# Kernel tuning notes

Measured on AMD Instinct MI355X. Metric: run time of the kernel, lower is better.

Reference implementation:

```python
import jax
import jax.numpy as jnp
from jax import lax
import numpy as np


D_MODEL = 1024
BATCH = 4
SEQ = 4096
DEPTH = 2

HEAD_DIM = 64
GROUP_HEADS = 4
GROUP_WIDTH = GROUP_HEADS * HEAD_DIM
N_GROUPS = 4
D_MIX = N_GROUPS * GROUP_WIDTH
ROPE_THETA = 500000.0
EPS = 1e-6
Q_BLOCK = 128
N_MEM = 256
XA_HEADS = 4
XA_WIDTH = XA_HEADS * HEAD_DIM
HG_CHUNK = 64
DSA_LATENT = 128
IDX_HEADS = 8
IDX_DIM = 32
DSA_TOPK_MAX = 256
CMP_BLOCK = 32
CMP_STRIDE = 16
CMP_HIDDEN = 256
SLC_BLOCK = 64
SLC_TOPN = 16
WINDOW = 512
ML_CHUNK = 64
CONV_WIDTH = 4
D_FF = -(-8 * D_MODEL // (3 * 256)) * 256

HG_SPLITS = (GROUP_WIDTH,) * 4
DSA_SPLITS = (GROUP_WIDTH, DSA_LATENT, IDX_HEADS * IDX_DIM, IDX_DIM, IDX_HEADS)
NSA_SPLITS = (GROUP_WIDTH,) + (HEAD_DIM,) * 6 + (3 * GROUP_HEADS,)
ML_SPLITS = (2 * GROUP_WIDTH, GROUP_WIDTH, GROUP_WIDTH, GROUP_HEADS, GROUP_HEADS)
GROUP_COLS = (sum(HG_SPLITS), sum(DSA_SPLITS), sum(NSA_SPLITS), sum(ML_SPLITS))
IN_COLS = sum(GROUP_COLS)


F32 = jnp.float32


def split_cols(t, sizes):
    return jnp.split(t, [int(s) for s in np.cumsum(sizes)[:-1]], axis=-1)


def split_heads(t, n):
    return t.reshape(t.shape[:-1] + (n, t.shape[-1] // n))


def rms_norm(t, g):
    t32 = t.astype(F32)
    y = t32 * lax.rsqrt(jnp.mean(t32 * t32, axis=-1, keepdims=True) + EPS)
    return (y * g.astype(F32)).astype(t.dtype)


def partial_rope(t, pos):
    d = t.shape[-1]
    rd = d // 4
    half = rd // 2
    inv = ROPE_THETA ** (-jnp.arange(half, dtype=F32) * 2.0 / rd)
    ang = pos.astype(F32)[:, None] * inv[None, :]
    cos = jnp.cos(ang)[:, None, :].astype(t.dtype)
    sin = jnp.sin(ang)[:, None, :].astype(t.dtype)
    x1, x2 = t[..., :half], t[..., half:rd]
    return jnp.concatenate([x1 * cos - x2 * sin, x2 * cos + x1 * sin, t[..., rd:]], axis=-1)


def masked_softmax(s, mask):
    s = jnp.where(mask, s.astype(F32), -jnp.inf)
    m = jnp.max(s, axis=-1, keepdims=True)
    m = jnp.where(jnp.isfinite(m), m, 0.0)
    e = jnp.exp(s - m)
    den = jnp.sum(e, axis=-1, keepdims=True)
    return e / jnp.where(den > 0, den, 1.0)


def gather_rows(table, idx):
    return jax.vmap(lambda tb, ix: tb[ix])(table, idx)


def causal_conv(t, w, b):
    y = lax.conv_general_dilated(t, w[:, None, :].astype(t.dtype), window_strides=(1,),
                                 padding=[(CONV_WIDTH - 1, 0)],
                                 dimension_numbers=('NWC', 'WIO', 'NWC'),
                                 feature_group_count=t.shape[-1])
    return y + b.astype(t.dtype)


def to_chunks(t, c):
    b_, l_, h_ = t.shape[:3]
    t = t.reshape((b_, l_ // c, c, h_) + t.shape[3:])
    return jnp.moveaxis(t, (1, 3), (0, 2))


def from_chunks(t):
    t = jnp.moveaxis(t, (0, 2), (1, 3))
    return t.reshape((t.shape[0], t.shape[1] * t.shape[2], t.shape[3]) + t.shape[4:])


def unblock(o):
    o = jnp.moveaxis(o, 0, 1)
    return o.reshape((o.shape[0], o.shape[1] * o.shape[2]) + o.shape[3:])


def hgrn2_mixer(cols, lb, o_gain):
    b_, l_ = cols.shape[:2]
    q, f, i, g = split_cols(cols, HG_SPLITS)
    q = split_heads(jax.nn.silu(q), GROUP_HEADS).astype(F32) * HEAD_DIM ** -0.5
    forget = lb + (1.0 - lb) * jax.nn.sigmoid(f.astype(F32))
    k = split_heads(1.0 - forget, GROUP_HEADS)
    logf = split_heads(jnp.log(forget), GROUP_HEADS)
    v = split_heads(i, GROUP_HEADS).astype(F32)
    tri = jnp.tril(jnp.ones((HG_CHUNK, HG_CHUNK), bool))[:, :, None]

    def step(state, inp):
        qc, kc, vc, gc = inp
        bcum = jnp.cumsum(gc, axis=2)
        o_inter = jnp.einsum('bhtk,bhkv->bhtv', qc * jnp.exp(bcum), state)
        diff = bcum[:, :, :, None, :] - bcum[:, :, None, :, :]
        decay = jnp.exp(jnp.where(tri, diff, -jnp.inf))
        attn = jnp.einsum('bhtk,bhsk,bhtsk->bhts', qc, kc, decay)
        out = o_inter + jnp.einsum('bhts,bhsv->bhtv', attn, vc)
        b_last = bcum[:, :, -1:, :]
        state = (jnp.exp(b_last[:, :, 0, :])[..., None] * state
                 + jnp.einsum('bhsk,bhsv->bhkv', kc * jnp.exp(b_last - bcum), vc))
        return state, out

    s0 = jnp.zeros((b_, GROUP_HEADS, HEAD_DIM, HEAD_DIM), F32)
    xs = (to_chunks(q, HG_CHUNK), to_chunks(k, HG_CHUNK), to_chunks(v, HG_CHUNK), to_chunks(logf, HG_CHUNK))
    _, o = lax.scan(step, s0, xs)
    o = rms_norm(from_chunks(o), o_gain).astype(cols.dtype)
    o = o * jax.nn.silu(split_heads(g, GROUP_HEADS))
    return o.reshape(b_, l_, GROUP_WIDTH)


def dsa_mixer(cols, pos, kv_gain, w_uk, w_uv, q_gain, k_gain, idxk_gain):
    b_, l_ = cols.shape[:2]
    q, ckv, iq, ik, iw = split_cols(cols, DSA_SPLITS)
    q = partial_rope(rms_norm(split_heads(q, GROUP_HEADS), q_gain), pos)
    ckv = rms_norm(ckv, kv_gain)
    k = partial_rope(rms_norm(ckv @ w_uk, k_gain)[:, :, None, :], pos)[:, :, 0]
    v = ckv @ w_uv
    iq = partial_rope(split_heads(iq, IDX_HEADS), pos)
    ik = partial_rope(rms_norm(ik, idxk_gain)[:, :, None, :], pos)[:, :, 0]
    iw = iw * (IDX_HEADS ** -0.5 * IDX_DIM ** -0.5)
    topk = min(DSA_TOPK_MAX, l_ // 4)
    key_pos = jnp.arange(l_)

    def block(bi):
        t0 = bi * Q_BLOCK
        qpos = t0 + jnp.arange(Q_BLOCK)
        qb = lax.dynamic_slice_in_dim(q, t0, Q_BLOCK, axis=1)
        iqb = lax.dynamic_slice_in_dim(iq, t0, Q_BLOCK, axis=1)
        iwb = lax.dynamic_slice_in_dim(iw, t0, Q_BLOCK, axis=1)
        rel = jax.nn.relu(jnp.einsum('bthd,bsd->bhts', iqb, ik))
        score = jnp.einsum('bhts,bth->bts', rel, iwb).astype(F32)
        causal = key_pos[None, :] <= qpos[:, None]
        score = jnp.where(causal[None], score, -jnp.inf)
        _, idx = lax.top_k(score, topk)
        k_sel = gather_rows(k, idx)
        v_sel = gather_rows(v, idx)
        s = jnp.einsum('bthd,btkd->bhtk', qb, k_sel) * HEAD_DIM ** -0.5
        p = masked_softmax(s, (idx <= qpos[None, :, None])[:, None]).astype(v.dtype)
        return jnp.einsum('bhtk,btkd->bthd', p, v_sel)

    o = unblock(lax.map(block, jnp.arange(l_ // Q_BLOCK)))
    return o.reshape(b_, l_, GROUP_WIDTH)


def nsa_mixer(cols, pos, pos_k, pos_v, k_w1, k_w2, v_w1, v_w2, q_gain, k_gains):
    b_, l_ = cols.shape[:2]
    scale = HEAD_DIM ** -0.5
    q, kc, vc, ks, vs, kw, vw, gates = split_cols(cols, NSA_SPLITS)
    q = rms_norm(split_heads(q, GROUP_HEADS), q_gain)
    q_rot = partial_rope(q, pos)
    gates = jax.nn.sigmoid(gates.reshape(b_, l_, 3, GROUP_HEADS, 1))

    n_cmp = (l_ - CMP_BLOCK) // CMP_STRIDE + 1
    cmp_idx = np.arange(n_cmp)[:, None] * CMP_STRIDE + np.arange(CMP_BLOCK)[None, :]

    def compress(t, pe, w1, w2):
        blk = (t[:, cmp_idx] + pe).reshape(b_, n_cmp, CMP_BLOCK * HEAD_DIM)
        return jax.nn.relu(blk @ w1) @ w2

    k_cmp = rms_norm(compress(kc, pos_k, k_w1, k_w2), k_gains[0])
    v_cmp = compress(vc, pos_v, v_w1, v_w2)
    cmp_vis = cmp_idx[:, -1][None, :] <= np.arange(l_)[:, None]
    p_cmp = masked_softmax(jnp.einsum('bthd,bjd->bhtj', q, k_cmp) * scale, cmp_vis)
    o_cmp = jnp.einsum('bhtj,bjd->bthd', p_cmp.astype(v_cmp.dtype), v_cmp)

    n_slc = l_ // SLC_BLOCK
    n_sel = min(SLC_TOPN, n_slc)
    st_c = np.arange(n_cmp) * CMP_STRIDE
    st_s = np.arange(n_slc) * SLC_BLOCK
    overlap = ((st_c[:, None] < st_s[None, :] + SLC_BLOCK)
               & (st_c[:, None] + CMP_BLOCK > st_s[None, :])).astype(np.float32)
    imp = jnp.einsum('bhtj,jn->btn', p_cmp, overlap)
    cur = np.arange(l_)[:, None] // SLC_BLOCK
    blk_id = np.arange(n_slc)[None, :]
    forced = (blk_id == 0) | (blk_id == cur) | (blk_id == cur - 1)
    imp = jnp.where(forced, jnp.inf, jnp.where(blk_id > cur, -jnp.inf, imp))
    _, sel = lax.top_k(imp, n_sel)

    k_s = partial_rope(rms_norm(ks, k_gains[1])[:, :, None], pos)[:, :, 0]
    k_blocks = k_s.reshape(b_, n_slc, SLC_BLOCK, HEAD_DIM)
    v_blocks = vs.reshape(b_, n_slc, SLC_BLOCK, HEAD_DIM)
    k_w = partial_rope(rms_norm(kw, k_gains[2])[:, :, None], pos)[:, :, 0]
    k_pad = jnp.pad(k_w, ((0, 0), (WINDOW, 0), (0, 0)))
    v_pad = jnp.pad(vw, ((0, 0), (WINDOW, 0), (0, 0)))

    def block(bi):
        t0 = bi * Q_BLOCK
        qpos = t0 + jnp.arange(Q_BLOCK)
        qb = lax.dynamic_slice_in_dim(q_rot, t0, Q_BLOCK, axis=1)
        sb = lax.dynamic_slice_in_dim(sel, t0, Q_BLOCK, axis=1)
        kb = gather_rows(k_blocks, sb)
        vb = gather_rows(v_blocks, sb)
        kpos = sb[..., None] * SLC_BLOCK + jnp.arange(SLC_BLOCK)
        s = jnp.einsum('bthd,btnsd->bhtns', qb, kb) * scale
        valid = (kpos <= qpos[None, :, None, None])[:, None]
        p = masked_softmax(s.reshape(b_, GROUP_HEADS, Q_BLOCK, n_sel * SLC_BLOCK),
                           valid.reshape(b_, 1, Q_BLOCK, n_sel * SLC_BLOCK))
        p = p.reshape(b_, GROUP_HEADS, Q_BLOCK, n_sel, SLC_BLOCK).astype(vb.dtype)
        o_slc = jnp.einsum('bhtns,btnsd->bthd', p, vb)
        kwb = lax.dynamic_slice_in_dim(k_pad, t0, WINDOW + Q_BLOCK, axis=1)
        vwb = lax.dynamic_slice_in_dim(v_pad, t0, WINDOW + Q_BLOCK, axis=1)
        wpos = t0 - WINDOW + jnp.arange(WINDOW + Q_BLOCK)
        dist = qpos[:, None] - wpos[None, :]
        wvalid = (dist >= 0) & (dist < WINDOW) & (wpos[None, :] >= 0)
        sw = jnp.einsum('bthd,bsd->bhts', qb, kwb) * scale
        pw = masked_softmax(sw, wvalid[None, None]).astype(vwb.dtype)
        o_swa = jnp.einsum('bhts,bsd->bthd', pw, vwb)
        return o_slc, o_swa

    o_slc, o_swa = lax.map(block, jnp.arange(l_ // Q_BLOCK))
    o = gates[:, :, 0] * o_cmp + gates[:, :, 1] * unblock(o_slc) + gates[:, :, 2] * unblock(o_swa)
    return o.reshape(b_, l_, GROUP_WIDTH)


def mlstm_mixer(cols, conv_w, conv_b, i_bias, f_bias, o_gain):
    b_, l_ = cols.shape[:2]
    qk, v, og, ig, fg = split_cols(cols, ML_SPLITS)
# ... rest of the reference not shown
```

## Files before the change

kernel.hip:

```cpp
#include <hip/hip_runtime.h>
#include <hip/hip_bf16.h>
#include <hip/hip_cooperative_groups.h>
#include <cstdio>
namespace cg = cooperative_groups;

#define DI __device__ __forceinline__
typedef unsigned short u16;
typedef unsigned long long u64;
typedef __attribute__((ext_vector_type(8))) short bf16x8;
typedef __attribute__((ext_vector_type(4))) short s16x4;
typedef __attribute__((ext_vector_type(16))) float f32x16;
typedef __attribute__((ext_vector_type(2))) float f32x2;
typedef __attribute__((ext_vector_type(4))) unsigned u32x4;
typedef __attribute__((ext_vector_type(4))) float f32x4v;
typedef __attribute__((ext_vector_type(2))) __bf16 bf16x2v;

constexpr int T_TOK = 16384, SEQL = 4096, NBATCH = 4, DM = 1024;
constexpr int NC = 3456;
constexpr int C_HGQ = 0, C_HGF = 256, C_HGI = 512, C_HGG = 768;
constexpr int C_DQ = 1024, C_CKV = 1280, C_IQ = 1408;
constexpr int C_NQ = 1664, C_KC = 1920, C_VC = 1984, C_KS = 2048, C_VS = 2112, C_KW = 2176, C_VW = 2240;
constexpr int C_MQ = 2304, C_MK = 2560, C_MV = 2816, C_MOG = 3072;
constexpr int C_IK = 3328, C_IW = 3360, C_GATES = 3368, C_IG = 3380, C_FG = 3384;
constexpr int IN_COLS = 3388, DFF = 2816;

constexpr size_t WO_IN = 0;
constexpr size_t WO_OUT = WO_IN + (size_t)NC * 1024;
constexpr size_t WO_Q = WO_OUT + 1024 * 1024;
constexpr size_t WO_KV = WO_Q + 256 * 1024;
constexpr size_t WO_O = WO_KV + 512 * 1024;
constexpr size_t WO_13 = WO_O + 1024 * 256;
constexpr size_t WO_2 = WO_13 + (size_t)5632 * 1024;
constexpr size_t WO_KW1 = WO_2 + (size_t)1024 * 2816;
constexpr size_t WO_VW1 = WO_KW1 + 256 * 2048;
constexpr size_t W_LAYER = WO_VW1 + 256 * 2048;

constexpr size_t al256(size_t x) { return (x + 255) & ~(size_t)255; }
constexpr size_t OFF_CTR = 0;
constexpr size_t OFF_BAR = 4096;
constexpr size_t OFF_ROPE64 = 4096 + 16384;
constexpr size_t OFF_ROPE32 = OFF_ROPE64 + 4096 * 8 * 8;
constexpr size_t OFF_BIAS1 = OFF_ROPE32 + 4096 * 4 * 8;
constexpr size_t OFF_WB = al256(OFF_BIAS1 + 4096);
constexpr size_t OFF_COLS = al256(OFF_WB + 2 * W_LAYER * 2);
constexpr size_t OFF_H = al256(OFF_COLS + (size_t)T_TOK * NC * 2);
constexpr size_t OFF_HGST = al256(OFF_H + (size_t)T_TOK * 1024 * 2);
constexpr size_t OFF_MLST = al256(OFF_HGST + (size_t)1024 * 4096 * 4);
constexpr size_t OFF_HGD = al256(OFF_MLST + (size_t)1024 * 4096 * 4);
constexpr size_t OFF_MLN = al256(OFF_HGD + 1024 * 64 * 4);
constexpr size_t OFF_MLSC = al256(OFF_MLN + 1024 * 64 * 4);
constexpr size_t OFF_DK = al256(OFF_MLSC + 3 * 1024 * 4);
constexpr size_t OFF_DVT = al256(OFF_DK + (size_t)T_TOK * 64 * 2);
constexpr size_t OFF_VST = al256(OFF_DVT + (size_t)T_TOK * 64 * 2);
constexpr size_t OFF_VWT = al256(OFF_VST + (size_t)T_TOK * 64 * 2);
constexpr size_t OFF_KCMP = al256(OFF_VWT + (size_t)T_TOK * 64 * 2);
constexpr size_t OFF_VCMPT = al256(OFF_KCMP + 4 * 256 * 64 * 2);
constexpr size_t OFF_HID = al256(OFF_VCMPT + 4 * 256 * 64 * 2);
constexpr size_t OFF_MEMH = al256(OFF_HID + 1024 * 512 * 2);
constexpr size_t OFF_MEMKV = al256(OFF_MEMH + 2 * 1024 * 1024 * 2);
constexpr size_t OFF_MEMVT = al256(OFF_MEMKV + 2 * 1024 * 512 * 2);
constexpr size_t OFF_IKC = al256(OFF_MEMVT + 2 * 4 * 256 * 256 * 2);
constexpr size_t OFF_WUKV = al256(OFF_IKC + (size_t)T_TOK * 32 * 2);
constexpr size_t OFF_KSC = al256(OFF_WUKV + 2 * 128 * 128 * 2);
constexpr size_t OFF_KWC = al256(OFF_KSC + (size_t)T_TOK * 64 * 2);
constexpr size_t OFF_END = al256(OFF_KWC + (size_t)T_TOK * 64 * 2);
static_assert(OFF_END <= (size_t)256 * 1024 * 1024, "workspace overflow");
constexpr size_t OFF_XQ = OFF_HGST;
constexpr size_t OFF_XO = OFF_MLST;
constexpr size_t OFF_G = OFF_COLS;

constexpr int SMEM_BYTES = 75776;
constexpr int NPHASE = 28;
#define DBG_SKIP 0
#define DBG_REP -2
#define DBG_SUB 15
#define DBG_ATT_REP 1
#define DBG_EPI_REP 1
#define DBG_SELREP 1
#define DBG_SLC_REP 1
#define DBG_SWA_REP 1
#define DBG_MK0 0
#define DBG_MK1 16

struct Params {
  const float* x; const float* mem; const float* lb_param; const float* norm_mix; const float* w_in; const float* w_out;
  const float* hg_o_gain; const float* dsa_kv_gain; const float* dsa_w_uk; const float* dsa_w_uv; const float* dsa_q_gain;
  const float* dsa_k_gain; const float* dsa_idxk_gain; const float* nsa_pos_k; const float* nsa_pos_v; const float* nsa_k_w1;
  const float* nsa_k_w2; const float* nsa_v_w1; const float* nsa_v_w2; const float* nsa_q_gain; const float* nsa_k_gains;
  const float* ml_conv_w; const float* ml_conv_b; const float* ml_i_bias; const float* ml_f_bias; const float* ml_o_gain;
  const float* norm_xa; const float* norm_mem; const float* xa_wq; const float* xa_wkv; const float* xa_wo; const float* xa_q_gain;
  const float* xa_k_gain; const float* norm_ffn; const float* ffn_w13; const float* ffn_w2;
  float* out; char* ws;
  int use_cg; int pad_;
};

DI int otid() { int t = __builtin_amdgcn_workitem_id_x(); asm volatile("" : "+v"(t)); return t; }
typedef __attribute__((address_space(1))) char gchar_t;
DI char* oq(char* x) { gchar_t* g = (gchar_t*)x; asm volatile("" : "+s"(g)); return (char*)g; }
template <class T> DI T* asg(T* q) { return (T*)(__attribute__((address_space(1))) T*)q; }
#define PWS (oq(p.ws))
DI float bf2f(u16 v) { return __uint_as_float(((unsigned)v) << 16); }
DI unsigned pack2(float a, float b) { f32x2 v = {a, b}; return __builtin_bit_cast(unsigned, __builtin_convertvector(v, bf16x2v)); }
DI u16 f2bf(float a) { return (u16)(pack2(a, 0.f) & 0xffffu); }
DI float sigmoidf_(float x) { return 1.f / (1.f + expf(-x)); }
DI float siluf_(float x) { return x / (1.f + expf(-x)); }
DI int crow(int reg, int h) { return (reg & 3) + 8 * (reg >> 2) + 4 * h; }
DI f32x16 zero16() { f32x16 z; for (int i = 0; i < 16; ++i) z[i] = 0.f; return z; }
#define MFMA_BF(a, b, c) __builtin_amdgcn_mfma_f32_32x32x16_bf16((a), (b), (c), 0, 0, 0)
#define MFMA_F32(a, b, c) __builtin_amdgcn_mfma_f32_32x32x2f32((a), (b), (c), 0, 0, 0)
DI float wave_sum(float v) { for (int o = 32; o; o >>= 1) v += __shfl_xor(v, o); return v; }
DI float wave_max(float v) { for (int o = 32; o; o >>= 1) v = fmaxf(v, __shfl_xor(v, o)); return v; }
DI void load4bf(const u16* p, float (&x)[4]) { uint2 v = *(const uint2*)p; x[0] = __uint_as_float(v.x << 16); x[1] = __uint_as_float(v.x & 0xffff0000u); x[2] = __uint_as_float(v.y << 16); x[3] = __uint_as_float(v.y & 0xffff0000u); }
DI void ld8bf(const u16* p, float (&x)[8]) {
  u32x4 v = *(const u32x4*)p;
  x[0] = __uint_as_float(v.x << 16); x[1] = __uint_as_float(v.x & 0xffff0000u);
  x[2] = __uint_as_float(v.y << 16); x[3] = __uint_as_float(v.y & 0xffff0000u);
  x[4] = __uint_as_float(v.z << 16); x[5] = __uint_as_float(v.z & 0xffff0000u);
  x[6] = __uint_as_float(v.w << 16); x[7] = __uint_as_float(v.w & 0xffff0000u);
}
DI void store4bf(u16* p, const float (&x)[4]) { uint2 v; v.x = pack2(x[0], x[1]); v.y = pack2(x[2], x[3]); *(uint2*)p = v; }

template <int W>
DI void rowop(float (&x)[4], int lg, const float* gain, bool do_norm, bool do_rope, int pos, const float2* ropetab) {
  if (do_norm) {
    float ss = x[0] * x[0] + x[1] * x[1] + x[2] * x[2] + x[3] * x[3];
#pragma unroll
    for (int o = W / 8; o >= 1; o >>= 1) ss += __shfl_xor(ss, o);
    float rstd = rsqrtf(ss * (1.f / W) + 1e-6f);
#pragma unroll
    for (int i = 0; i < 4; ++i) x[i] = x[i] * rstd * gain[lg * 4 + i];
  }
  if (do_rope) {
    constexpr int HALF = W / 8, LPH = HALF / 4;
    float xp[4];
#pragma unroll
    for (int i = 0; i < 4; ++i) xp[i] = __shfl_xor(x[i], LPH);
    const float4* tp = (const float4*)(ropetab + pos * HALF + (lg % LPH) * 4);
    const float4 c01 = tp[0], c23 = tp[1];
    const float cs[4] = {c01.x, c01.z, c23.x, c23.z};
    const float sn[4] = {c01.y, c01.w, c23.y, c23.w};
    const bool rot = lg < 2 * LPH;
    const bool isx2 = lg >= LPH;
#pragma unroll
    for (int i = 0; i < 4; ++i) {
      float rv = isx2 ? (x[i] * cs[i] + xp[i] * sn[i]) : (x[i] * cs[i] - xp[i] * sn[i]);
      x[i] = rot ? rv : x[i];
    }
  }
// ... 246 lines not shown
      u16* Kn = kvs + (cur ^ 1) * KV_BUF;
      *(u32x4*)(Kn + krow * 72 + kseg * 8) = rk;
      *(u32x4*)(Kn + 32 * 72 + vrow * 40 + vseg * 8) = rv;
    }
    __syncthreads();
  }
}

DI unsigned lowmask(int n) { return n <= 0 ? 0u : (n >= 32 ? 0xffffffffu : ((1u << n) - 1u)); }

DI void dsa_scores(f32x16& sc, const bf16x8& kf0, const bf16x8& kf1, int h, const u16* iqrow, const float (&wq)[8]) {
  {
    bf16x8 q0 = *(const bf16x8*)(iqrow + 256 + h * 8);
    bf16x8 q1 = *(const bf16x8*)(iqrow + 256 + 16 + h * 8);
    sc = zero16();
    sc = MFMA_BF(kf0, q0, sc);
    sc = MFMA_BF(kf1, q1, sc);
  }
#pragma unroll
  for (int hh = 0; hh < 8; ++hh) {
    bf16x8 q0 = *(const bf16x8*)(iqrow + hh * 32 + h * 8);
    bf16x8 q1 = *(const bf16x8*)(iqrow + hh * 32 + 16 + h * 8);
    f32x16 a = zero16();
    a = MFMA_BF(kf0, q0, a);
    a = MFMA_BF(kf1, q1, a);
#pragma unroll
    for (int reg = 0; reg < 16; ++reg) sc[reg] = fmaf(wq[hh], __builtin_fabsf(a[reg]), sc[reg]);
    if (hh & 1) __builtin_amdgcn_sched_barrier(0);
  }
}
DI unsigned okey_of(float s) {
  unsigned u = __float_as_uint(s + 0.f);
  return u ^ ((unsigned)((int)u >> 31) | 0x80000000u);
}

template <int MODE>
DI void dsa_hist_tiles(unsigned* hist, const u16* ikc, const u16* iqrow, const float (&wq)[8], int w, int r, int h, int lane, int ntile, int tq,
                       unsigned mhi, unsigned mlo, int shm, int shd, bool last_idx) {
  int kt = w;
  bf16x8 n0, n1;
  if (kt < ntile) { const u16* kp = ikc + (size_t)(kt * 32 + r) * 32 + h * 8; n0 = *(const bf16x8*)kp; n1 = *(const bf16x8*)(kp + 16); }
  for (; kt < ntile; kt += 4) {
    bf16x8 kf0 = n0, kf1 = n1;
    if (kt + 4 < ntile) { const u16* kp = ikc + (size_t)((kt + 4) * 32 + r) * 32 + h * 8; n0 = *(const bf16x8*)kp; n1 = *(const bf16x8*)(kp + 16); }
    f32x16 sc;
    dsa_scores(sc, kf0, kf1, h, iqrow, wq);
#pragma unroll
    for (int reg = 0; reg < 16; ++reg) {
      const int sidx = kt * 32 + crow(reg, h);
      const unsigned ok = okey_of(sc[reg]);
      bool sel = sidx <= tq;
      unsigned digit;
      if (MODE == 0) { digit = ok >> 24; }
      else if (MODE == 1) { sel = sel && ((ok >> shm) == mhi); digit = (ok >> shd) & 255u; }
      else { const unsigned ri = 4095u - (unsigned)sidx; sel = sel && (ok == mhi) && (last_idx ? ((ri >> 4) == mlo) : true); digit = last_idx ? (ri & 15u) : (ri >> 4); }
      const int addr = sel ? (r * 257 + (int)digit) : (32 * 257 + lane);
      atomicAdd(&hist[addr], 1u);
    }
  }
}

constexpr int DSA_CAP = 64;

DI void job_dsa(const Params& p, int layer, int b, int tt, char* smem, int mode) {
  const int tid = otid(), lane = tid & 63, w = tid >> 6, r = lane & 31, h = lane >> 5;
  const int t0 = tt * 32, ntile = tt + 1;
  u16* cols = (u16*)(PWS + OFF_COLS);
  const u16* cb = cols + (size_t)b * SEQL * NC;
  const u16* ikc = (const u16*)(PWS + OFF_IKC) + (size_t)b * SEQL * 32;
  unsigned* hist = (unsigned*)smem;
  unsigned* candk = (unsigned*)smem;
  unsigned* candi = (unsigned*)(smem + 8192);
  unsigned* candn = (unsigned*)(smem + 16384);
  u16* Qs = (u16*)smem;
  u16* kvs = (u16*)(smem + 18432);
  unsigned* maskw = (unsigned*)(smem + 37888);
  unsigned* segs = (unsigned*)(smem + 54272);
  unsigned* prehi = (unsigned*)(smem + 55296);
  unsigned* prelo = (unsigned*)(smem + 55424);
  unsigned* need = (unsigned*)(smem + 55552);
  int* flags = (int*)(smem + 55680);
  const float2* rope64 = (const float2*)(PWS + OFF_ROPE64);

  unsigned* gmask = (unsigned*)((u16*)(PWS + OFF_H) + (size_t)(b * SEQL + t0) * 1024 + 256);
  if (mode == 0) {
  const u16* qrow = cb + (size_t)(t0 + r) * NC;
  u16* iqs = (u16*)(smem + 55808);
  for (int i = 0; i < 4; ++i) {
    int c = tid + 256 * i; int row = c >> 5, seg = c & 31;
    *(u32x4*)(iqs + row * 296 + seg * 8) = *(const u32x4*)(cb + (size_t)(t0 + row) * NC + C_IQ + seg * 8);
  }
  const u16* iqrow = iqs + r * 296;
  float wq[8];
  { float a[4], c[4]; load4bf(qrow + C_IW, a); load4bf(qrow + C_IW + 4, c);
#pragma unroll
    for (int i = 0; i < 4; ++i) { wq[i] = 0.5f * a[i]; wq[4 + i] = 0.5f * c[i]; } }

  if (tid < 32) { prehi[tid] = 0; prelo[tid] = 0; int nd = t0 + tid + 1; need[tid] = nd < 256 ? nd : 256; }
  if (tid < 16) flags[tid] = 0;
  __syncthreads();
  {
    int row = tid >> 3, lg = tid & 7;
    const u16* wr = cb + (size_t)(t0 + row) * NC + C_IW;
    float acc4[4] = {0.f, 0.f, 0.f, 0.f};
#pragma unroll
    for (int hh = 0; hh < 8; ++hh) {
      float wv = 0.5f * bf2f(wr[hh]);
      float x[4]; load4bf(iqs + row * 296 + hh * 32 + lg * 4, x);
#pragma unroll
      for (int i = 0; i < 4; ++i) acc4[i] = fmaf(wv, x[i], acc4[i]);
    }
    store4bf(iqs + row * 296 + 256 + lg * 4, acc4);
  }
  const int tq = t0 + r;
  int lastpass = 0;
  bool fast = false;
  for (int pass = 0; pass < 6; ++pass) {
    for (int i = tid; i < 32 * 257 + 64; i += 256) hist[i] = 0;
    __syncthreads();
    const unsigned mhi = prehi[r], mlo = prelo[r];
    if (pass == 0) dsa_hist_tiles<0>(hist, ikc, iqrow, wq, w, r, h, lane, ntile, tq, mhi, mlo, 0, 0, false);
    else if (pass < 4) dsa_hist_tiles<1>(hist, ikc, iqrow, wq, w, r, h, lane, ntile, tq, mhi, mlo, 32 - 8 * pass, 24 - 8 * pass, false);
    else dsa_hist_tiles<2>(hist, ikc, iqrow, wq, w, r, h, lane, ntile, tq, mhi, mlo, 0, 0, pass == 5);
    __syncthreads();
    {
      int row = tid >> 3, part = tid & 7;
      unsigned sum = 0;
      for (int i = 0; i < 32; ++i) sum += hist[row * 257 + part * 32 + i];
      segs[row * 8 + part] = sum;
    }
    __syncthreads();
    if ((tid & 7) == 0) {
      int row = tid >> 3;
      unsigned nd = need[row], cum = 0;
      int pt = 7;
      for (; pt > 0; --pt) { unsigned c = segs[row * 8 + pt]; if (cum + c >= nd) break; cum += c; }
      int bin = pt * 32 + 31;
      for (; bin > pt * 32; --bin) { unsigned c = hist[row * 257 + bin]; if (cum + c >= nd) break; cum += c; }
      unsigned cnt = hist[row * 257 + bin];
      if (pass < 4) prehi[row] = (prehi[row] << 8) | (unsigned)bin;
      else if (pass == 4) prelo[row] = (unsigned)bin;
      else prelo[row] = (prelo[row] << 4) | (unsigned)bin;
      need[row] = nd - cum;
      if (cnt != nd - cum) atomicOr(&flags[pass], 1);
      if (pass == 1 && cnt > (unsigned)DSA_CAP) atomicOr(&flags[8], 1);
    }
    __syncthreads();
    lastpass = pass;
    if (flags[pass] == 0) break;
    if (pass == 1 && flags[8] == 0) { fast = true; break; }
  }
  if (fast) {
    if (tid < 32) candn[tid] = 0;
    __syncthreads();
    const unsigned t16 = prehi[r];
    int kt = w;
    bf16x8 n0, n1;
    if (kt < ntile) { const u16* kp = ikc + (size_t)(kt * 32 + r) * 32 + h * 8; n0 = *(const bf16x8*)kp; n1 = *(const bf16x8*)(kp + 16); }
    for (; kt < ntile; kt += 4) {
      bf16x8 kf0 = n0, kf1 = n1;
      if (kt + 4 < ntile) { const u16* kp = ikc + (size_t)((kt + 4) * 32 + r) * 32 + h * 8; n0 = *(const bf16x8*)kp; n1 = *(const bf16x8*)(kp + 16); }
      f32x16 sc;
      dsa_scores(sc, kf0, kf1, h, iqrow, wq);
      unsigned word = 0;
#pragma unroll
      for (int reg = 0; reg < 16; ++reg) {
        const int sidx = kt * 32 + crow(reg, h);
        const unsigned ok = okey_of(sc[reg]);
        const unsigned hi16 = ok >> 16;
        const bool valid = sidx <= tq;
        word |= (valid && hi16 > t16) ? (1u << crow(reg, h)) : 0u;
        if (valid && hi16 == t16) {
          unsigned slot = atomicAdd(&candn[r], 1u);
          if (slot < (unsigned)DSA_CAP) { candk[r * 64 + slot] = ok; candi[r * 64 + slot] = (unsigned)sidx; }
        }
      }
      word |= __shfl_xor(word, 32);
      if (h == 0) maskw[kt * 32 + r] = word;
    }
    __syncthreads();
    {
      int row = tid >> 3, j8 = tid & 7;
      unsigned nc = candn[row]; nc = nc < (unsigned)DSA_CAP ? nc : (unsigned)DSA_CAP;
      const unsigned nd = need[row];
      for (unsigned i = j8; i < nc; i += 8) {
        unsigned ki = candk[row * 64 + i], ii = candi[row * 64 + i];
        unsigned rank = 0;
        for (unsigned k = 0; k < nc; ++k) { unsigned kk = candk[row * 64 + k], ik2 = candi[row * 64 + k]; rank += (kk > ki || (kk == ki && ik2 < ii)) ? 1u : 0u; }
        if (rank < nd) atomicOr(&maskw[(ii >> 5) * 32 + row], 1u << (ii & 31u));
      }
    }
  } else {
    unsigned thi = prehi[r], tlo = prelo[r];
    if (lastpass < 3) thi <<= (24 - 8 * lastpass);
    if (lastpass < 4) tlo = 0; else if (lastpass == 4) tlo <<= 4;
    int kt = w;
    bf16x8 n0, n1;
    if (kt < ntile) { const u16* kp = ikc + (size_t)(kt * 32 + r) * 32 + h * 8; n0 = *(const bf16x8*)kp; n1 = *(const bf16x8*)(kp + 16); }
    for (; kt < ntile; kt += 4) {
      bf16x8 kf0 = n0, kf1 = n1;
      if (kt + 4 < ntile) { const u16* kp = ikc + (size_t)((kt + 4) * 32 + r) * 32 + h * 8; n0 = *(const bf16x8*)kp; n1 = *(const bf16x8*)(kp + 16); }
      f32x16 sc;
      dsa_scores(sc, kf0, kf1, h, iqrow, wq);
      unsigned word = 0;
#pragma unroll
      for (int reg = 0; reg < 16; ++reg) {
        const int sidx = kt * 32 + crow(reg, h);
        const unsigned ok = okey_of(sc[reg]);
        const unsigned ri = 4095u - (unsigned)sidx;
        bool sel = (sidx <= tq) && (ok > thi || (ok == thi && ri >= tlo));
        word |= sel ? (1u << crow(reg, h)) : 0u;
      }
      word |= __shfl_xor(word, 32);
      if (h == 0) maskw[kt * 32 + r] = word;
    }
  }
  __syncthreads();
  for (int i = 0; i < 16; ++i) {
    int idx = tid + 256 * i; int rr = idx >> 7, kt = idx & 127;
    if (kt < ntile) gmask[(size_t)rr * 512 + kt] = maskw[kt * 32 + rr];
  }
  return;
  }
  for (int i = 0; i < 16; ++i) {
    int idx = tid + 256 * i; int rr = idx >> 7, kt = idx & 127;
    if (kt < ntile) maskw[kt * 32 + rr] = gmask[(size_t)rr * 512 + kt];
  }
  __syncthreads();
  {
    const int tokbase = b * SEQL + t0;
    auto src = [&](int slot, int rr) { return cols + (size_t)(tokbase + rr) * NC + C_DQ + slot * 64; };
    auto posf = [&](int slot, int rr) { return t0 + rr; };
    stage_q(Qs, src, posf, p.dsa_q_gain + layer * 64, true, true, rope64, 0.125f * 1.44269504f);
  }
  __syncthreads();
  bf16x8 qf[4];
  load_qfrags(qf, Qs, w, r, h);
  AttnAcc acc; attn_init(acc);
  const u16* Kb = (const u16*)(PWS + OFF_DK) + (size_t)b * SEQL * 64;
  const u16* Vtb = (const u16*)(PWS + OFF_DVT) + (size_t)b * 64 * SEQL;
  for (int rep = 0; rep < DBG_ATT_REP; ++rep) { attn_init(acc);
  attn_run(acc, qf, Kb, 64, SEQL - 1, Vtb, SEQL, ntile, [&](int i) { return i; }, [&](int kt) { return maskw[kt * 32 + r]; }, kvs); }
  float lt = acc.l + __shfl_xor(acc.l, 32);
  float inv = lt > 0.f ? 1.f / lt : 0.f;
  u16* mixed = (u16*)(PWS + OFF_H);
  u16* orow = mixed + (size_t)(b * SEQL + t0 + r) * 1024 + 256 + w * 64;
#pragma unroll
  for (int g = 0; g < 4; ++g) {
    float x0[4], x1[4];
#pragma unroll
    for (int i = 0; i < 4; ++i) { x0[i] = acc.o0[4 * g + i] * inv; x1[i] = acc.o1[4 * g + i] * inv; }
    store4bf(orow + 8 * g + 4 * h, x0);
    store4bf(orow + 32 + 8 * g + 4 * h, x1);
  }
}

DI void job_nsa(const Params& p, int layer, int b, int tt, char* smem) {
  const int tid = otid(), lane = tid & 63, w = tid >> 6, r = lane & 31, h = lane >> 5;
  const int t0 = tt * 32;
  const int t = t0 + r;
  u16* cols = (u16*)(PWS + OFF_COLS);
  const u16* cb = cols + (size_t)b * SEQL * NC;
  u16* Qs = (u16*)smem;
  u16* kvs = (u16*)(smem + 18432);
  float* stage = (float*)(smem + 37888);
  float* imp = (float*)(smem + 54272);
  unsigned* selm = (unsigned*)(smem + 62464);
  int* tlist = (int*)(smem + 62720);
  int* nlist = (int*)(smem + 63744);
  const float2* rope64 = (const float2*)(PWS + OFF_ROPE64);
  const float qscale = 0.125f * 1.44269504f;
  const int tokbase = b * SEQL + t0;
  auto src = [&](int slot, int rr) { return cols + (size_t)(tokbase + rr) * NC + C_NQ + slot * 64; };
  auto posf = [&](int slot, int rr) { return t0 + rr; };

  stage_q(Qs, src, posf, p.nsa_q_gain + layer * 64, true, false, rope64, qscale);
  __syncthreads();
  bf16x8 qf[4];
  load_qfrags(qf, Qs, w, r, h);
  const u16* Kc_g = (const u16*)(PWS + OFF_KCMP) + (size_t)b * 256 * 64;
  const u16* Vc_g = (const u16*)(PWS + OFF_VCMPT) + (size_t)b * 64 * 256;
  const int jmax = t >= 31 ? ((t - 31) >> 4) : -1;
  const int ntc = ((2 * tt) >> 5) + 1;
  AttnAcc ac; attn_init(ac);
  attn_run(ac, qf, Kc_g, 64, 255, Vc_g, 256, ntc, [&](int i) { return i; }, [&](int kt) { return lowmask(jmax + 1 - kt * 32); }, kvs);
  float lt = ac.l + __shfl_xor(ac.l, 32);
  float inv_c = lt > 0.f ? 1.f / lt : 0.f;
  float mb_c = (ac.m == -INFINITY) ? 0.f : ac.m;
  for (int i = tid; i < 64 * 32; i += 256) imp[i] = 0.f;
  if (tid < 64) selm[tid] = 0;
  {
    const int krow = tid >> 3, kseg = tid & 7;
    u32x4 rk = *(const u32x4*)(Kc_g + (size_t)krow * 64 + kseg * 8);
    __syncthreads();
    *(u32x4*)(kvs + krow * 72 + kseg * 8) = rk;
    __syncthreads();
    for (int kt = 0; kt < ntc; ++kt) {
      const u16* Kc = kvs + (kt & 1) * KV_BUF;
      if (kt + 1 < ntc) rk = *(const u32x4*)(Kc_g + (size_t)((kt + 1) * 32 + krow) * 64 + kseg * 8);
      f32x16 s = zero16();
#pragma unroll
      for (int ks = 0; ks < 4; ++ks) { bf16x8 kf = *(const bf16x8*)(Kc + r * 72 + ks * 16 + h * 8); s = MFMA_BF(kf, qf[ks], s); }
      unsigned mw = lowmask(jmax + 1 - kt * 32);
#pragma unroll
      for (int reg = 0; reg < 16; ++reg) {
        bool bit = (mw >> crow(reg, h)) & 1u;
        float pv = bit ? __builtin_amdgcn_exp2f(s[reg] - mb_c) * inv_c : 0.f;
        stage[w * 1024 + crow(reg, h) * 32 + r] = pv;
      }
// ... 787 lines not shown
          int l = j >> 5, kv = (j >> 4) & 1, ng = j & 15;
          const float* pe = (kv ? p.nsa_pos_v : p.nsa_pos_k) + (size_t)l * 2048;
          const float* w1 = (kv ? p.nsa_v_w1 : p.nsa_k_w1) + (size_t)l * 2048 * 256;
          int nl = tid & 15, kp = tid >> 4;
          float a = 0.f;
#pragma unroll 8
          for (int k = kp * 128; k < kp * 128 + 128; ++k) a = fmaf(pe[k], w1[(size_t)k * 256 + ng * 16 + nl], a);
          float* red = (float*)smem;
          red[kp * 16 + nl] = a;
          __syncthreads();
          if (tid < 16) {
            float t = 0.f;
            for (int q = 0; q < 16; ++q) t += red[q * 16 + tid];
            ((float*)(PWS + OFF_BIAS1))[(l * 2 + kv) * 256 + ng * 16 + tid] = t;
          }
        } else if ((j -= NBIAS) < NUKV) {
          u16* wt = (u16*)(PWS + OFF_WUKV) + (size_t)j * 128 * 128;
          const float* uk = p.dsa_w_uk + (size_t)j * 128 * 64;
          const float* uv = p.dsa_w_uv + (size_t)j * 128 * 64;
          for (int e = tid; e < 128 * 128; e += 256) { int n = e >> 7, k = e & 127; wt[e] = f2bf(n < 64 ? uk[k * 64 + n] : uv[k * 64 + (n - 64)]); }
        } else if ((j -= NUKV) < NROPE) {
          int e = j * 256 + tid;
          int pos = e / 12, f = e % 12;
          float inv = f < 8 ? exp2f(-(float)f * (18.931568569324174f / 8.f)) : exp2f(-(float)(f - 8) * (18.931568569324174f / 4.f));
          float angf = (float)pos * inv;
          double ang = (double)angf;
          double k = rint(ang * 0.15915494309189535);
          float rr = (float)(ang - k * 6.283185307179586);
          float2 cs = make_float2(cosf(rr), sinf(rr));
          if (f < 8) ((float2*)(PWS + OFF_ROPE64))[pos * 8 + f] = cs; else ((float2*)(PWS + OFF_ROPE32))[pos * 4 + (f - 8)] = cs;
        } else if ((j -= NROPE) < NMEM) {
          int l = j >> 6, row0 = (j & 63) * 16;
          job_rmsnorm(p.mem, p.norm_mem + l * 1024, (u16*)(PWS + OFF_MEMH) + (size_t)l * 1024 * 1024, nullptr, row0);
        } else if ((j -= NMEM) < NCONV) {
          int l = j / 936, q = j % 936;
          const float* src; int K, Nsrc, mode, ntn; size_t dst;
          if (q < 216) { src = p.w_in + (size_t)l * 1024 * IN_COLS; K = 1024; Nsrc = IN_COLS; mode = 1; dst = WO_IN; ntn = 54; }
          else if ((q -= 216) < 64) { src = p.w_out + (size_t)l * 1024 * 1024; K = 1024; Nsrc = 1024; mode = 0; dst = WO_OUT; ntn = 16; }
          else if ((q -= 64) < 16) { src = p.xa_wq + (size_t)l * 1024 * 256; K = 1024; Nsrc = 256; mode = 0; dst = WO_Q; ntn = 4; }
          else if ((q -= 16) < 32) { src = p.xa_wkv + (size_t)l * 1024 * 512; K = 1024; Nsrc = 512; mode = 0; dst = WO_KV; ntn = 8; }
          else if ((q -= 32) < 16) { src = p.xa_wo + (size_t)l * 256 * 1024; K = 256; Nsrc = 1024; mode = 0; dst = WO_O; ntn = 16; }
          else if ((q -= 16) < 352) { src = p.ffn_w13 + (size_t)l * 1024 * 5632; K = 1024; Nsrc = 5632; mode = 2; dst = WO_13; ntn = 88; }
          else if ((q -= 352) < 176) { src = p.ffn_w2 + (size_t)l * 2816 * 1024; K = 2816; Nsrc = 1024; mode = 0; dst = WO_2; ntn = 16; }
          else if ((q -= 176) < 32) { src = p.nsa_k_w1 + (size_t)l * 2048 * 256; K = 2048; Nsrc = 256; mode = 0; dst = WO_KW1; ntn = 4; }
          else { q -= 32; src = p.nsa_v_w1 + (size_t)l * 2048 * 256; K = 2048; Nsrc = 256; mode = 0; dst = WO_VW1; ntn = 4; }
          job_convert(src, K, Nsrc, WB + (size_t)l * W_LAYER + dst, mode, q % ntn, q / ntn, (float*)smem);
        } else {
          j -= NCONV;
          job_rmsnorm(p.x, p.norm_mix, Hb, p.out, j * 16);
        }
      }
    } else if (kind == 0) {
      const int NG = 128 * 27, NM = layer == 0 ? 2 * 8 * 4 : 0;
      while ((j = next_job(&ctr[ph], s_job)) < NG + NM) {
        if (j < NG) gemm_tile<0, 0>(Hb, 1024, WL + WO_IN, 1024, j / 27, j % 27, smem, cols, NC, nullptr, 0);
        else { int q = j - NG; int l = q >> 5, tm = (q >> 2) & 7, tn = q & 3;
          gemm_tile<0, 0>((const u16*)(PWS + OFF_MEMH) + (size_t)l * 1024 * 1024, 1024, WB + (size_t)l * W_LAYER + WO_KV, 1024, tm, tn, smem,
                          (u16*)(PWS + OFF_MEMKV) + (size_t)l * 1024 * 512, 512, nullptr, 0); }
      }
    } else if (kind == 1) {
      const int NP = 512, NM = layer == 0 ? 64 : 0;
      while ((j = next_job(&ctr[ph], s_job)) < NP + NM) {
        if (j < NP) job_prep(p, layer, j, smem); else job_memkv_post(p, j - NP, smem);
      }
    } else if (kind == 2) {
      const int ND = 512, NCG = 32, NML = 1024, NHG = 1024;
      while ((j = next_job(&ctr[ph], s_job)) < ND + NCG + NML + NHG) {
        if (j < ND) { if (sub & 1) job_dsa(p, layer, j & 3, 127 - (j >> 2), smem, 0); }
        else if ((j -= ND) < NCG) { if (sub & 2) {
          int kv = j >> 4, tm = (j >> 1) & 7, tn = j & 1;
          gemm_tile<3, 1>(cols, 0, WL + (kv ? WO_VW1 : WO_KW1), 2048, tm, tn, smem, (u16*)(PWS + OFF_HID) + kv * 256, 512,
                          (const float*)(PWS + OFF_BIAS1) + (layer * 2 + kv) * 256, kv ? C_VC : C_KC); }
        } else if ((j -= NCG) < NML) { if (sub & 4) job_ml_A(p, layer, j, smem); }
        else { if (sub & 8) job_hg_A(p, layer, j - NML, smem); }
      }
    } else if (kind == 3) {
      const int NS = 256, NC2 = 128;
      while ((j = next_job(&ctr[ph], s_job)) < 512 + 2 * NS + NC2) {
        if (j < 512) job_dsa(p, layer, j & 3, 127 - (j >> 2), smem, 1);
        else if ((j -= 512) < NS) job_ml_scan(p, j); else if (j < 2 * NS) job_hg_scan(p, j - NS); else job_cmp2(p, layer, j - 2 * NS, smem);
      }
    } else if (kind == 4) {
      const int NN = 512, NML = 1024, NHG = 1024;
      while ((j = next_job(&ctr[ph], s_job)) < NN + NML + NHG) {
        if (j < NN) { if (sub & 1) job_nsa(p, layer, j & 3, 127 - (j >> 2), smem); }
        else if ((j -= NN) < NML) { if (sub & 2) job_ml_C(p, layer, j, smem); }
        else { if (sub & 4) job_hg_C(p, layer, j - NML, smem); }
      }
    } else if (kind == 5) {
      if (!(DBG_SKIP & 1)) while ((j = next_job(&ctr[ph], s_job)) < 128 * 8) gemm_tile<1, 0>(Hb, 1024, WL + WO_OUT, 1024, j >> 3, j & 7, smem, p.out, 1024, nullptr, 0, DBG_MK0, DBG_MK1);
    } else if (kind == 6 || kind == 10 || kind == 13) {
      if (kind == 13 && layer == 1) {   }
      else {
        const float* g = kind == 6 ? p.norm_xa + layer * 1024 : (kind == 10 ? p.norm_ffn + layer * 1024 : p.norm_mix + (layer + 1) * 1024);
        while ((j = next_job(&ctr[ph], s_job)) < 1024) job_rmsnorm(p.out, g, Hb, nullptr, j * 16);
      }
    } else if (kind == 7) {
      while ((j = next_job(&ctr[ph], s_job)) < 128 * 2) gemm_tile<0, 0>(Hb, 1024, WL + WO_Q, 1024, j >> 1, j & 1, smem, (u16*)(PWS + OFF_XQ), 256, nullptr, 0);
    } else if (kind == 8) {
      while ((j = next_job(&ctr[ph], s_job)) < 512) job_xattn(p, layer, j >> 7, (j >> 5) & 3, j & 31, smem);
    } else if (kind == 9) {
      if (!(DBG_SKIP & 2)) while ((j = next_job(&ctr[ph], s_job)) < 128 * 8) gemm_tile<1, 0>((const u16*)(PWS + OFF_XO), 256, WL + WO_O, 256, j >> 3, j & 7, smem, p.out, 1024, nullptr, 0);
    } else if (kind == 11) {
      while ((j = next_job(&ctr[ph], s_job)) < 128 * 44) gemm_tile<2, 0>(Hb, 1024, WL + WO_13, 1024, j / 44, j % 44, smem, (u16*)(PWS + OFF_G), DFF, nullptr, 0);
    } else if (kind == 12) {
      if (!(DBG_SKIP & 4)) while ((j = next_job(&ctr[ph], s_job)) < 128 * 8) gemm_tile<1, 0>((const u16*)(PWS + OFF_G), DFF, WL + WO_2, DFF, j >> 3, j & 7, smem, p.out, 1024, nullptr, 0);
    }
    if (ph2 + 1 < 2 * NPHASE) { if (p.use_cg) grid.sync(); else xcd_barrier(xb); }
  }
}

extern "C" void kernel_launch(void* const* d_in, const int* in_sizes, int n_in, void* d_out, int out_size, void* d_ws, size_t ws_size,
                              hipStream_t stream) {
  static int grid_blocks = 0;
  if (!grid_blocks) {
    int dev = 0, cus = 0, per_cu = 0;
    hipGetDevice(&dev);
    hipDeviceGetAttribute(&cus, hipDeviceAttributeMultiprocessorCount, dev);
    hipOccupancyMaxActiveBlocksPerMultiprocessor(&per_cu, fwd_megakernel, 256, 0);
    if (per_cu > 2) per_cu = 2;
    if (per_cu < 1) per_cu = 1;
    grid_blocks = cus * per_cu;
  }
  Params p{};
  const float** pp = (const float**)&p;
  for (int i = 0; i < 36; ++i) pp[i] = (const float*)d_in[i];
  p.out = (float*)d_out;
  p.ws = (char*)d_ws;
  p.use_cg = 0; p.pad_ = 0;
  hipMemsetAsync(d_ws, 0, 4096 + 16384, stream);
  void* args[] = {&p};
  hipError_t e = hipLaunchCooperativeKernel((void*)fwd_megakernel, dim3(grid_blocks), dim3(256), args, 0, stream);
  if (e != hipSuccess) fprintf(stderr, "cooperative launch failed: %s (grid %d)\n", hipGetErrorString(e), grid_blocks);
}
```

Baseline: 2.941 ms.

## Split DSA top-k selection and attention across three phases with persisted radix state

The DSA job now runs in three modes that spread across phases. Mode 0 does the first radix-histogram pass, mode 1 does the second, and mode 2 (moved into phase kind 4) finishes the remaining passes and then runs the attention. Per-tile selection state (prefix bits, remaining need, pass and fast/done flags) is saved in a new global workspace buffer. The precomputed mask no longer round-trips through global memory; mode 2 builds the mask and runs attention in one job. This spreads the DSA load over phases so it balances better with the other jobs, at the cost of redoing the index-query setup in every mode and longer jobs in phase 4.

```diff
diff --git a/kernel.hip b/kernel.hip
--- a/kernel.hip
+++ b/kernel.hip
@@ -63,7 +63,8 @@
 constexpr size_t OFF_WUKV = al256(OFF_IKC + (size_t)T_TOK * 32 * 2);
 constexpr size_t OFF_KSC = al256(OFF_WUKV + 2 * 128 * 128 * 2);
 constexpr size_t OFF_KWC = al256(OFF_KSC + (size_t)T_TOK * 64 * 2);
-constexpr size_t OFF_END = al256(OFF_KWC + (size_t)T_TOK * 64 * 2);
+constexpr size_t OFF_DSAST = al256(OFF_KWC + (size_t)T_TOK * 64 * 2);
+constexpr size_t OFF_END = al256(OFF_DSAST + 512 * 128 * 4);
 static_assert(OFF_END <= (size_t)256 * 1024 * 1024, "workspace overflow");
 constexpr size_t OFF_XQ = OFF_HGST;
 constexpr size_t OFF_XO = OFF_MLST;
@@ -476,8 +477,7 @@
   int* flags = (int*)(smem + 55680);
   const float2* rope64 = (const float2*)(PWS + OFF_ROPE64);
 
-  unsigned* gmask = (unsigned*)((u16*)(PWS + OFF_H) + (size_t)(b * SEQL + t0) * 1024 + 256);
-  if (mode == 0) {
+  unsigned* gst = (unsigned*)(PWS + OFF_DSAST) + (size_t)(b * 128 + tt) * 128;
   const u16* qrow = cb + (size_t)(t0 + r) * NC;
   u16* iqs = (u16*)(smem + 55808);
   for (int i = 0; i < 4; ++i) {
@@ -490,7 +490,15 @@
 #pragma unroll
     for (int i = 0; i < 4; ++i) { wq[i] = 0.5f * a[i]; wq[4 + i] = 0.5f * c[i]; } }
 
-  if (tid < 32) { prehi[tid] = 0; prelo[tid] = 0; int nd = t0 + tid + 1; need[tid] = nd < 256 ? nd : 256; }
+  int lastpass = 0;
+  bool fast = false, done = false;
+  if (mode == 0) {
+    if (tid < 32) { prehi[tid] = 0; prelo[tid] = 0; int nd = t0 + tid + 1; need[tid] = nd < 256 ? nd : 256; }
+  } else {
+    if (tid < 32) { prehi[tid] = gst[tid]; prelo[tid] = gst[32 + tid]; need[tid] = gst[64 + tid]; }
+    lastpass = (int)gst[96]; done = gst[97] != 0u; fast = gst[98] != 0u;
+    if (mode == 1 && done) return;
+  }
   if (tid < 16) flags[tid] = 0;
   __syncthreads();
   {
@@ -507,9 +515,9 @@
     store4bf(iqs + row * 296 + 256 + lg * 4, acc4);
   }
   const int tq = t0 + r;
-  int lastpass = 0;
-  bool fast = false;
-  for (int pass = 0; pass < 6; ++pass) {
+  const int pbeg = mode == 0 ? 0 : (mode == 1 ? 1 : ((done || fast) ? 6 : 2));
+  const int pend = mode == 0 ? 1 : (mode == 1 ? 2 : 6);
+  for (int pass = pbeg; pass < pend; ++pass) {
     for (int i = tid; i < 32 * 257 + 64; i += 256) hist[i] = 0;
     __syncthreads();
     const unsigned mhi = prehi[r], mlo = prelo[r];
@@ -541,8 +549,13 @@
     }
     __syncthreads();
     lastpass = pass;
-    if (flags[pass] == 0) break;
+    if (flags[pass] == 0) { done = true; break; }
     if (pass == 1 && flags[8] == 0) { fast = true; break; }
+  }
+  if (mode < 2) {
+    if (tid < 32) { gst[tid] = prehi[tid]; gst[32 + tid] = prelo[tid]; gst[64 + tid] = need[tid]; }
+    if (tid == 0) { gst[96] = (unsigned)lastpass; gst[97] = done ? 1u : 0u; gst[98] = fast ? 1u : 0u; }
+    return;
   }
   if (fast) {
     if (tid < 32) candn[tid] = 0;
@@ -608,17 +621,6 @@
       word |= __shfl_xor(word, 32);
       if (h == 0) maskw[kt * 32 + r] = word;
     }
-  }
-  __syncthreads();
-  for (int i = 0; i < 16; ++i) {
-    int idx = tid + 256 * i; int rr = idx >> 7, kt = idx & 127;
-    if (kt < ntile) gmask[(size_t)rr * 512 + kt] = maskw[kt * 32 + rr];
-  }
-  return;
-  }
-  for (int i = 0; i < 16; ++i) {
-    int idx = tid + 256 * i; int rr = idx >> 7, kt = idx & 127;
-    if (kt < ntile) maskw[kt * 32 + rr] = gmask[(size_t)rr * 512 + kt];
   }
   __syncthreads();
   {
@@ -1572,7 +1574,9 @@
       }
     } else if (kind == 4) {
       const int NN = 512, NML = 1024, NHG = 1024;
-      while ((j = next_job(&ctr[ph], s_job)) < NN + NML + NHG) {
+      while ((j = next_job(&ctr[ph], s_job)) < 512 + NN + NML + NHG) {
+        if (j < 512) { job_dsa(p, layer, j & 3, 127 - (j >> 2), smem, 2); continue; }
+        j -= 512;
         if (j < NN) { if (sub & 1) job_nsa(p, layer, j & 3, 127 - (j >> 2), smem); }
         else if ((j -= NN) < NML) { if (sub & 2) job_ml_C(p, layer, j, smem); }
         else { if (sub & 4) job_hg_C(p, layer, j - NML, smem); }
```

After: 2.876 ms. -2.2%, faster.
